# Kernel tuning notes

Measured on AMD Instinct MI355X. Metric: run time of the kernel, lower is better.

The kernel has to match this reference:

```python
import math
import jax, jax.numpy as jnp
from jax import lax
import numpy as np

D_MODEL = 2048
BATCH = 16
SEQ = 2048
DEPTH = 4

GRID_W = 64
CTX_LEN = 256
EPS = 1e-6

D_MIX = D_MODEL
N_GROUPS = 4
GROUP_W = D_MIX // N_GROUPS
S5_WIDTH = GROUP_W
S5_CH_PER_GROUP = 16
S5_GROUPS = S5_WIDTH // S5_CH_PER_GROUP
S5_STATE = 64
S5_MIN_NEG = -1e-4
ML_HEADS = 4
ML_HEAD_DIM = GROUP_W // ML_HEADS
MLSTM_CHUNK = 64
MLA_HEADS = 4
MLA_NOPE = 128
MLA_ROPE = 64
MLA_QK = MLA_NOPE + MLA_ROPE
MLA_V = GROUP_W // MLA_HEADS
MLA_Q_LORA = 384
MLA_KV_LORA = 128
ATTN_SCALE = MLA_QK ** -0.5
ROPE_BASE = 10000.0
Q_BLOCK = 128
LRU_WIDTH = GROUP_W
LRU_BLOCKS = 4
LRU_BLOCK_W = LRU_WIDTH // LRU_BLOCKS
LRU_CONV = 4
LRU_C = 8.0
D_FF = 4 * D_MODEL
IN_SPLITS = (S5_WIDTH, GROUP_W, GROUP_W, GROUP_W, GROUP_W, 4 * ML_HEADS,
             MLA_Q_LORA, MLA_KV_LORA, MLA_ROPE, LRU_WIDTH, LRU_WIDTH)
IN_COLS = sum(IN_SPLITS)


def rmsnorm(x, w):
    xf = x.astype(jnp.float32)
    y = xf * lax.rsqrt(jnp.mean(xf * xf, axis=-1, keepdims=True) + EPS)
    return (y * w.astype(jnp.float32)).astype(x.dtype)


def modulate(h, shift, scale):
    return h * (1.0 + scale) + shift


def split_cols(z):
    idx = np.cumsum(np.array(IN_SPLITS))[:-1].tolist()
    return jnp.split(z, idx, axis=-1)


def last_state(h, reverse):
    return h[:, 0] if reverse else h[:, -1]


def _real_combine(e1, e2):
    a1, b1 = e1
    a2, b2 = e2
    return a1 * a2, a2 * b1 + b2


def linear_scan(a, b, h0, reverse):
    if reverse:
        a, b = jnp.flip(a, 1), jnp.flip(b, 1)
    if h0 is not None:
        b = b.at[:, 0].add(a[:, 0] * h0)
    _, h = lax.associative_scan(_real_combine, (a, b), axis=1)
    return jnp.flip(h, 1) if reverse else h


def _complex_combine(e1, e2):
    a1r, a1i, b1r, b1i = e1
    a2r, a2i, b2r, b2i = e2
    return (a1r * a2r - a1i * a2i, a1r * a2i + a1i * a2r,
            a2r * b1r - a2i * b1i + b2r, a2r * b1i + a2i * b1r + b2i)


def complex_scan(ar, ai, br, bi, h0, reverse):
    ar = jnp.broadcast_to(ar, br.shape)
    ai = jnp.broadcast_to(ai, br.shape)
    if reverse:
        br, bi = jnp.flip(br, 1), jnp.flip(bi, 1)
    if h0 is not None:
        h0r, h0i = h0
        br = br.at[:, 0].add(ar[:, 0] * h0r - ai[:, 0] * h0i)
        bi = bi.at[:, 0].add(ar[:, 0] * h0i + ai[:, 0] * h0r)
    _, _, hr, hi = lax.associative_scan(_complex_combine, (ar, ai, br, bi), axis=1)
    if reverse:
        hr, hi = jnp.flip(hr, 1), jnp.flip(hi, 1)
    return hr, hi


def s5_mixer(u_l, u_c, lam_re, lam_im, log_dt, b_re, b_im, c_re, c_im, d_skip, glu_w, glu_b, need_ctx):
    def groups(u):
        return u.astype(jnp.float32).reshape(u.shape[0], u.shape[1], S5_GROUPS, S5_CH_PER_GROUP)
    gl, gc = groups(u_l), groups(u_c)
    y_l, y_c = 0.0, 0.0
    for d in range(2):
        rev = d == 1
        lr = jnp.minimum(lam_re[d].astype(jnp.float32), S5_MIN_NEG)
        li = lam_im[d].astype(jnp.float32)
        dt = jnp.exp(log_dt[d].astype(jnp.float32))[:, None]
        mag = jnp.exp(lr * dt)
        ar, ai = mag * jnp.cos(li * dt), mag * jnp.sin(li * dt)
        den = lr * lr + li * li
        fr = ((ar - 1.0) * lr + ai * li) / den
        fi = (ai * lr - (ar - 1.0) * li) / den
        bbr = fr[..., None] * b_re[d] - fi[..., None] * b_im[d]
        bbi = fr[..., None] * b_im[d] + fi[..., None] * b_re[d]

        def drive(u):
            return (jnp.einsum('blgc,gpc->blgp', u, bbr), jnp.einsum('blgc,gpc->blgp', u, bbi))

        def readout(sr, si):
            return jnp.einsum('blgp,gcp->blgc', sr, c_re[d]) - jnp.einsum('blgp,gcp->blgc', si, c_im[d])

        sc_r, sc_i = complex_scan(ar, ai, *drive(gc), None, rev)
        sl_r, sl_i = complex_scan(ar, ai, *drive(gl), (last_state(sc_r, rev), last_state(sc_i, rev)), rev)
        y_l = y_l + readout(sl_r, sl_i)
        if need_ctx:
            y_c = y_c + readout(sc_r, sc_i)

    def finish(y, u):
        y = y.reshape(u.shape[0], u.shape[1], S5_WIDTH) + d_skip * u.astype(jnp.float32)
        y = jax.nn.gelu(y)
        return y * jax.nn.sigmoid(y @ glu_w + glu_b)

    return finish(y_l, u_l), (finish(y_c, u_c) if need_ctx else None)


def mlstm_scan(q, k, v, logi, logf, state0, with_output):
    B_, H_, L_, dh = q.shape
    nc = L_ // MLSTM_CHUNK
    lower = jnp.tril(jnp.ones((MLSTM_CHUNK, MLSTM_CHUNK), dtype=bool))

    def chunks(t):
        return jnp.moveaxis(t.reshape((B_, H_, nc, MLSTM_CHUNK) + t.shape[3:]), 2, 0)

    def step(carry, xs):
        C, n, m = carry
        qc, kc, vc, li, lf = xs
        b = jnp.cumsum(lf, axis=-1)
        b_last = b[..., -1]
        w_log = b_last[..., None] - b + li
        m_new = jnp.maximum(b_last + m, jnp.max(w_log, axis=-1))
        decay = jnp.exp(b_last + m - m_new)
        w = jnp.exp(w_log - m_new[..., None])
        C_new = decay[..., None, None] * C + jnp.einsum('bhs,bhsd,bhse->bhde', w, vc, kc)
        n_new = decay[..., None] * n + jnp.einsum('bhs,bhse->bhe', w, kc)
        if not with_output:
            return (C_new, n_new, m_new), None
        g = b + m[..., None]
        d_log = jnp.where(lower, b[..., :, None] - b[..., None, :] + li[..., None, :], -jnp.inf)
        m_t = jnp.maximum(g, jnp.max(d_log, axis=-1))
        inter = jnp.exp(g - m_t)
        s = jnp.einsum('bhtd,bhsd->bhts', qc, kc) * jnp.exp(d_log - m_t[..., None])
        num = inter[..., None] * jnp.einsum('bhde,bhte->bhtd', C, qc) + jnp.einsum('bhts,bhsd->bhtd', s, vc)
        den = inter * jnp.einsum('bhe,bhte->bht', n, qc) + jnp.sum(s, axis=-1)
        h = num / jnp.maximum(jnp.abs(den), jnp.exp(-m_t))[..., None]
        return (C_new, n_new, m_new), h

    state, h = lax.scan(step, state0, tuple(chunks(t) for t in (q, k, v, logi, logf)))
    if with_output:
        h = jnp.moveaxis(h, 0, 2).reshape(B_, H_, L_, dh)
    return h, state


def mlstm_mixer(q_l, k_l, v_l, o_l, g_l, q_c, k_c, v_c, o_c, g_c, ig_bias, fg_bias, out_norm, need_ctx):
    def heads(t):
        return jnp.transpose(t.astype(jnp.float32).reshape(t.shape[0], t.shape[1], ML_HEADS, ML_HEAD_DIM), (0, 2, 1, 3))

    def gates(g, d):
        g = g.astype(jnp.float32).reshape(g.shape[0], g.shape[1], 2, 2, ML_HEADS)
        logi = g[:, :, d, 0] + ig_bias[d]
        logf = jax.nn.log_sigmoid(g[:, :, d, 1] + fg_bias[d])
        return (jnp.transpose(logi, (0, 2, 1)), jnp.transpose(logf, (0, 2, 1)))

    k_scale = ML_HEAD_DIM ** -0.5
    lat = (heads(q_l), heads(k_l) * k_scale, heads(v_l))
    ctx = (heads(q_c), heads(k_c) * k_scale, heads(v_c))
    B_ = q_l.shape[0]
    zero = (jnp.zeros((B_, ML_HEADS, ML_HEAD_DIM, ML_HEAD_DIM), jnp.float32),
            jnp.zeros((B_, ML_HEADS, ML_HEAD_DIM), jnp.float32),
            jnp.zeros((B_, ML_HEADS), jnp.float32))
    h_l, h_c = 0.0, 0.0
    for d in range(2):
        flip = (lambda t: jnp.flip(t, axis=2)) if d == 1 else (lambda t: t)
        seq_c = [flip(t) for t in ctx + gates(g_c, d)]
        seq_l = [flip(t) for t in lat + gates(g_l, d)]
        out_c, state = mlstm_scan(*seq_c, zero, need_ctx)
        out_l, _ = mlstm_scan(*seq_l, state, True)
        h_l = h_l + flip(out_l)
        if need_ctx:
            h_c = h_c + flip(out_c)

    def finish(h, o):
        hn = rmsnorm(h, out_norm[:, None, :])
        hn = jnp.transpose(hn, (0, 2, 1, 3)).reshape(o.shape[0], o.shape[1], GROUP_W)
        return hn * jax.nn.sigmoid(o.astype(jnp.float32))

    return finish(h_l, o_l), (finish(h_c, o_c) if need_ctx else None)


def axial_angles(n_tokens):
    n_rows = n_tokens // GRID_W
    rows = jnp.repeat(jnp.arange(n_rows, dtype=jnp.float32), GRID_W)
    cols = jnp.tile(jnp.arange(GRID_W, dtype=jnp.float32), n_rows)
    n_freq = MLA_ROPE // 4
    inv_freq = ROPE_BASE ** (-jnp.arange(n_freq, dtype=jnp.float32) / n_freq)
    return rows[:, None] * inv_freq, cols[:, None] * inv_freq


def rotate_pairs(x, ang):
    f = ang.shape[-1]
    cos, sin = jnp.cos(ang)[None, :, None, :], jnp.sin(ang)[None, :, None, :]
    x1, x2 = x[..., :f].astype(jnp.float32), x[..., f:].astype(jnp.float32)
    return jnp.concatenate([x1 * cos - x2 * sin, x2 * cos + x1 * sin], axis=-1)


def rope_2d(x, ang_row, ang_col):
    half = MLA_ROPE // 2
    rope = x[..., MLA_NOPE:]
    rot = jnp.concatenate([rotate_pairs(rope[..., :half], ang_row), rotate_pairs(rope[..., half:], ang_col)], axis=-1)
    return jnp.concatenate([x[..., :MLA_NOPE], rot.astype(x.dtype)], axis=-1)


def mla_queries(cq, q_a_norm, w_q_up, q_norm, angles):
    q = (rmsnorm(cq, q_a_norm) @ w_q_up).reshape(cq.shape[0], cq.shape[1], MLA_HEADS, MLA_QK)
    q = rmsnorm(q, q_norm)
    return q if angles is None else rope_2d(q, *angles)


def mla_keys_values(ckv, kr, kv_a_norm, w_kv_up, k_norm, angles):
    B_, L_ = ckv.shape[:2]
    kv = (rmsnorm(ckv, kv_a_norm) @ w_kv_up).reshape(B_, L_, MLA_HEADS, MLA_NOPE + MLA_V)
    k_rope = jnp.broadcast_to(kr[:, :, None, :], (B_, L_, MLA_HEADS, MLA_ROPE))
    k = rmsnorm(jnp.concatenate([kv[..., :MLA_NOPE], k_rope], axis=-1), k_norm)
    k = k if angles is None else rope_2d(k, *angles)
    return k, kv[..., MLA_NOPE:]


def attend(q, k, v):
# ... rest of the reference not shown
```

## Files before the change

kernel.hip:

```cpp
#include <hip/hip_runtime.h>
#include <cstdio>
#include <cstdint>
#ifndef GEMM_ALIGN
#define GEMM_ALIGN true
#endif
#ifndef GEMM_SP2
#define GEMM_SP2 true
#endif
#ifndef MLP_CHUNK
#define MLP_CHUNK 8192
#endif
#ifndef STAG_GROUPS
#define STAG_GROUPS 1
#define STAG_SLEEP 64
#endif
#ifndef EPI_NT
#define EPI_NT 0
#endif
#ifndef S5_IN_L4
#define S5_IN_L4 0
#endif
#ifndef MLP_ALT
#define MLP_ALT 0
#endif
// ... 7 lines not shown

constexpr int DM = 2048, NB = 16, SEQ = 2048, CTXL = 256, DEPTH = 4, DFF = 8192;
constexpr int RL = NB * SEQ;
constexpr int RC = NB * CTXL;
constexpr int RT = RL + RC;
constexpr int TOK = SEQ + CTXL;
constexpr int NZ = 4176, LDZ = 4352;
constexpr int ZU = 0, ZMQ = 512, ZMK = 1024, ZMV = 1536, ZMO = 2048, ZMG = 2560, ZCQ = 2576, ZCKV = 2960, ZKR = 3088, ZLX = 3152, ZLG = 3664;
constexpr int NMOD = 6 * DM;
constexpr float EPS = 1e-6f;
constexpr int NWAVES = 8, NTHR = 512;

enum { I_X = 0, I_C, I_CTX, I_CCTX, I_ADAW, I_ADAB, I_N1W, I_N2W, I_WIN, I_WOUT, I_S5LRE, I_S5LIM, I_S5LDT, I_S5BRE, I_S5BIM, I_S5CRE, I_S5CIM, I_S5D, I_S5GLUW, I_S5GLUB,
       I_MLIG, I_MLFG, I_MLON, I_QAN, I_WQUP, I_KVAN, I_WKVUP, I_QN, I_KN, I_LCW, I_LCB, I_LWA, I_LBA, I_LWX, I_LBX, I_LLAM, I_W1, I_W2, N_IN };

constexpr size_t MiB = 1u << 20;
#ifndef WS_SKEW
#define WS_SKEW 1
#endif
#ifndef BLK_LAYOUT
#define BLK_LAYOUT 1
#endif
__host__ __device__ __forceinline__ size_t blk_off(int row, int col, int nct) { return BLK_LAYOUT ? (((size_t)((row >> 8) * nct + (col >> 8))) << 16) + (size_t)((row & 255) * 256 + (col & 255)) : (size_t)row * (size_t)(256 * nct) + col; }
constexpr size_t WS_CTL = 0, CTL_ZERO_BYTES = 1 * MiB;
constexpr size_t WS_MODS = 1 * MiB;
constexpr size_t WS_S5A = 5 * MiB;
constexpr size_t WS_S5BB = 5 * MiB + 512 * 1024;
constexpr size_t WS_S5CM = 6 * MiB + 512 * 1024;
constexpr size_t WS_LRUC = 7 * MiB + 512 * 1024;
constexpr size_t WS_ROPE = 7 * MiB + 640 * 1024;
constexpr size_t WS_W = 8 * MiB;
constexpr size_t WS_WIN = WS_W;
constexpr size_t WS_WOUT = WS_WIN + 17 * MiB;
constexpr size_t WS_W1 = WS_WOUT + 8 * MiB;
constexpr size_t WS_W2 = WS_W1 + 32 * MiB;
constexpr size_t WS_WGLU = WS_W2 + 32 * MiB;
constexpr size_t WS_WQUP = WS_WGLU + 1 * MiB;
constexpr size_t WS_WKVUP = WS_WQUP + 1 * MiB;
constexpr size_t WS_WLRU = WS_WKVUP + 1 * MiB;
constexpr size_t WS_X = WS_WLRU + 2 * MiB;
constexpr size_t WS_H = WS_X + 288 * MiB + WS_SKEW * 129 * 256;
constexpr size_t WS_Z = WS_H + 144 * MiB + WS_SKEW * 67 * 256;
constexpr size_t WS_Y = WS_Z + 306 * MiB + WS_SKEW * 201 * 256;
constexpr size_t WS_HID = WS_Y + 144 * MiB + WS_SKEW * 37 * 256;
constexpr size_t WS_T = WS_HID + 128 * MiB + WS_SKEW * 93 * 256;
constexpr size_t WS_XS = WS_H;
constexpr size_t WS_AQ = WS_H + 36 * MiB;
constexpr size_t WS_AKV = WS_H + 63 * MiB;
constexpr size_t WS_Q = WS_H;
constexpr size_t WS_K = WS_H + 54 * MiB;
constexpr size_t WS_VT = WS_H + 108 * MiB;
constexpr size_t WS_QRAW = WS_HID;
constexpr size_t WS_KVRAW = WS_HID + 54 * MiB;
constexpr size_t WS_A5 = WS_HID;
constexpr size_t WS_LOGA = WS_T;
constexpr size_t WS_GB = WS_T + 72 * MiB;
constexpr size_t WS_YS = WS_T + 144 * MiB;
constexpr size_t WS_MH = WS_T + 216 * MiB;
constexpr size_t WS_LH = WS_T + 288 * MiB;
constexpr size_t WS_MODP = WS_Z;
constexpr size_t WS_LSUM = WS_T + 360 * MiB;
constexpr size_t WS_SHW = WS_T + 368 * MiB;
constexpr size_t WS_SSP = WS_T + 372 * MiB;
constexpr size_t WS_RSTD = WS_T + 377 * MiB;
constexpr size_t WS_END = WS_T + 378 * MiB;
static_assert(WS_END <= (size_t)1536 * MiB, "d_ws map exceeds 4 x largest input tensor");

constexpr int CW_TMO = 0, CW_CODE = 1;
constexpr int CW_BAR = 4096;
constexpr int CW_QUEUE = 8192;

constexpr int RING_OFF = 0, RING_BYTES = 131072;
constexpr int LDSCTL_OFF = RING_BYTES, MISC_OFF = LDSCTL_OFF + 320;
constexpr int LDS_BYTES = 147456;

#define GAS __attribute__((address_space(1)))
#define LAS __attribute__((address_space(3)))
typedef unsigned short bf16;
typedef unsigned v4u __attribute__((ext_vector_type(4)));
typedef unsigned v2u __attribute__((ext_vector_type(2)));
typedef float f32x4 __attribute__((ext_vector_type(4)));
typedef float f32x16 __attribute__((ext_vector_type(16)));
typedef short bf16x8 __attribute__((ext_vector_type(8)));
typedef short bf16x4 __attribute__((ext_vector_type(4)));
typedef GAS unsigned gu32;
#define RLX_AGENT __ATOMIC_RELAXED, __HIP_MEMORY_SCOPE_AGENT
#define LDS_WAIT() asm volatile("s_waitcnt lgkmcnt(0)" ::: "memory")
#define VM_WAIT() asm volatile("s_waitcnt vmcnt(0)" ::: "memory")
__device__ __forceinline__ unsigned f2bf(float f) { unsigned u = __builtin_bit_cast(unsigned, f); return (u + 0x7fffu + ((u >> 16) & 1u)) >> 16; }
typedef __bf16 bf16x2_t __attribute__((ext_vector_type(2)));
typedef float f32x2_t __attribute__((ext_vector_type(2)));
__device__ __forceinline__ unsigned pk2(float lo, float hi) { const f32x2_t v = {lo, hi}; const bf16x2_t b = __builtin_convertvector(v, bf16x2_t); return __builtin_bit_cast(unsigned, b); }
__device__ __forceinline__ float bf2f(unsigned b) { return __builtin_bit_cast(float, b << 16); }
__device__ __forceinline__ float bflo(unsigned w) { return __builtin_bit_cast(float, w << 16); }
__device__ __forceinline__ float bfhi(unsigned w) { return __builtin_bit_cast(float, w & 0xffff0000u); }
__device__ __forceinline__ void unpack8(const v4u w, float (&f)[8]) { f[0] = bflo(w.x); f[1] = bfhi(w.x); f[2] = bflo(w.y); f[3] = bfhi(w.y); f[4] = bflo(w.z); f[5] = bfhi(w.z); f[6] = bflo(w.w); f[7] = bfhi(w.w); }
__device__ __forceinline__ v4u pack8(const float (&f)[8]) { v4u w; w.x = pk2(f[0], f[1]); w.y = pk2(f[2], f[3]); w.z = pk2(f[4], f[5]); w.w = pk2(f[6], f[7]); return w; }
__device__ __forceinline__ float sigmoidf_(float x) { return __builtin_amdgcn_rcpf(1.f + __expf(-x)); }
__device__ __forceinline__ float gelu_tanh(float x) { const float u = 0.7978845608028654f * (x + 0.044715f * x * x * x); const float t = 1.f - 2.f * __builtin_amdgcn_rcpf(1.f + __expf(2.f * u)); return 0.5f * x * (1.f + t); }
__device__ __forceinline__ float softplusf_(float x) { return fmaxf(x, 0.f) + log1pf(__expf(-fabsf(x))); }
__device__ __forceinline__ float logsigmoidf_(float x) { return fminf(x, 0.f) - log1pf(__expf(-fabsf(x))); }
__device__ __forceinline__ float shx(float v, int mask, int lane) { return __builtin_bit_cast(float, __builtin_amdgcn_ds_bpermute((lane ^ mask) << 2, __builtin_bit_cast(int, v))); }
__device__ __forceinline__ float shup(float v, int delta, int lane) { return __builtin_bit_cast(float, __builtin_amdgcn_ds_bpermute(((lane - delta) & 63) << 2, __builtin_bit_cast(int, v))); }
__device__ __forceinline__ float wave_sum(float v, int lane) {
#pragma unroll
    for (int o = 1; o < 64; o <<= 1) v += shx(v, o, lane);
    return v;
}
__device__ __forceinline__ v4u zero_v4u() { unsigned z = 0u; asm volatile("" : "+v"(z)); return (v4u){z, z, z, z}; }
__device__ __forceinline__ int row_scan(int b, int dir, int p) {
// ... 86 lines not shown
#pragma unroll
            for (int m = 0; m < 4; ++m) { const size_t off = (size_t)(row0 + ai * HALF + m * 16) * 2048 + col0;
#pragma unroll
                for (int bj = 0; bj < 2; ++bj)
#pragma unroll
                    for (int n = 0; n < 2; ++n) xv[m][bj][n] = *(const f32x4*)(xin + off + bj * HALF + n * 4); }
#pragma unroll
            for (int m = 0; m < 4; ++m) { const size_t off = (size_t)(row0 + ai * HALF + m * 16) * 2048 + col0;
#pragma unroll
                for (int bj = 0; bj < 2; ++bj)
#pragma unroll
                    for (int n = 0; n < 2; ++n) *(f32x4*)(xout + off + bj * HALF + n * 4) = xv[m][bj][n] + gv[bj][n] * acc[ai][bj][m][n]; }
            asm volatile("" ::: "memory");
        }
    }
};
typedef EpiResT<false> EpiRes;
__device__ __forceinline__ float sigm(float x) { return __builtin_amdgcn_rcpf(1.f + __expf(-x)); }
struct EpiGlu {
    static constexpr bool PERM = true, AFTER_DRAIN = false;
    const bf16_t* A5; bf16_t* Y; int ldy; const float* bias;
    __device__ __forceinline__ void operator()(const f32x4 (&acc)[2][2][4][2], const Unit& u, int wr, int wc, int fr, int fq) const {
        const int row0 = u.pm * BM + wr * 64 + fr, col0 = u.pn * BM + wc * 32 + 8 * fq;
        f32x4 bv[2][2];
#pragma unroll
        for (int bj = 0; bj < 2; ++bj)
#pragma unroll
            for (int n = 0; n < 2; ++n) bv[bj][n] = *(const f32x4*)(bias + col0 + bj * HALF + 4 * n);
#pragma unroll
        for (int ai = 0; ai < 2; ++ai)
#pragma unroll
            for (int m = 0; m < 4; ++m) { const int row = row0 + ai * HALF + m * 16;
#pragma unroll
                for (int bj = 0; bj < 2; ++bj) { const u32x4 aw = *(const u32x4*)(A5 + (size_t)row * 512 + col0 + bj * HALF);
                    const f32x4 v0 = acc[ai][bj][m][0] + bv[bj][0], v1 = acc[ai][bj][m][1] + bv[bj][1];
                    const float a0 = bf_lo(aw.x), a1 = bf_hi(aw.x), a2 = bf_lo(aw.y), a3 = bf_hi(aw.y), a4 = bf_lo(aw.z), a5 = bf_hi(aw.z), a6 = bf_lo(aw.w), a7 = bf_hi(aw.w);
                    u32x4 w; w.x = cvt_pk_bf16(a0 * sigm(v0[0]), a1 * sigm(v0[1])); w.y = cvt_pk_bf16(a2 * sigm(v0[2]), a3 * sigm(v0[3]));
                    w.z = cvt_pk_bf16(a4 * sigm(v1[0]), a5 * sigm(v1[1])); w.w = cvt_pk_bf16(a6 * sigm(v1[2]), a7 * sigm(v1[3]));
                    *(u32x4*)(Y + (size_t)row * ldy + col0 + bj * HALF) = w; } }
    }
};
struct EpiLru {
    static constexpr bool PERM = true, AFTER_DRAIN = false;
    const bf16_t* XS; bf16_t* LOGA; bf16_t* GB; const float* cst;
    __device__ __forceinline__ void operator()(const f32x4 (&acc)[2][2][4][2], const Unit& u, int wr, int wc, int fr, int fq) const {
        const int row0 = u.pm * BM + wr * 64 + fr, d = u.pn >> 2, nb = u.pn & 3, ch0 = nb * 128 + wc * 32 + 8 * fq;
        const float* cp = cst + d * 512 + ch0;
#pragma unroll
        for (int ai = 0; ai < 2; ++ai)
#pragma unroll
            for (int m = 0; m < 4; ++m) { const int row = row0 + ai * HALF + m * 16;
                const u32x4 xw = *(const u32x4*)(XS + (size_t)row * 512 + ch0);
                const float xs[8] = {bf_lo(xw.x), bf_hi(xw.x), bf_lo(xw.y), bf_hi(xw.y), bf_lo(xw.z), bf_hi(xw.z), bf_lo(xw.w), bf_hi(xw.w)};
                u32x4 w1, w2;
#pragma unroll
                for (int n = 0; n < 2; ++n) { const f32x4 bav = *(const f32x4*)(cp + 4 * n), bxv = *(const f32x4*)(cp + 1024 + 4 * n), spv = *(const f32x4*)(cp + 2048 + 4 * n);
                    float la[4], gb[4];
#pragma unroll
                    for (int i = 0; i < 4; ++i) { const float r = sigm(acc[ai][0][m][n][i] + bav[i]), ig = sigm(acc[ai][1][m][n][i] + bxv[i]); const float l = -8.f * r * spv[i];
                        la[i] = l; const float x2 = 2.f * l;
                        const float em = -x2 * (1.f + 0.5f * x2 * (1.f + (1.f / 3.f) * x2 * (1.f + 0.25f * x2 * (1.f + 0.2f * x2 * (1.f + (1.f / 6.f) * x2)))));
                        gb[i] = __builtin_amdgcn_sqrtf(fmaxf(x2 > -0.25f ? em : 1.f - __expf(x2), 0.f)) * (ig * xs[4 * n + i]); }
                    w1[2 * n] = cvt_pk_bf16(la[0], la[1]); w1[2 * n + 1] = cvt_pk_bf16(la[2], la[3]); w2[2 * n] = cvt_pk_bf16(gb[0], gb[1]); w2[2 * n + 1] = cvt_pk_bf16(gb[2], gb[3]); }
                *(u32x4*)(LOGA + (size_t)row * 1024 + d * 512 + ch0) = w1; *(u32x4*)(GB + (size_t)row * 1024 + d * 512 + ch0) = w2;
                asm volatile("" ::: "memory"); }
    }
};
struct EpiNull {
    static constexpr bool PERM = false, AFTER_DRAIN = false;
    __device__ __forceinline__ void operator()(const f32x4 (&acc)[2][2][4][2], const Unit& u, int wr, int wc, int fr, int fq) const {
#pragma unroll
        for (int ai = 0; ai < 2; ++ai)
#pragma unroll
            for (int bj = 0; bj < 2; ++bj)
#pragma unroll
                for (int m = 0; m < 4; ++m)
#pragma unroll
                    for (int n = 0; n < 2; ++n) asm volatile("" :: "v"(acc[ai][bj][m][n]));
    }
};

template <bool XIN_F32> struct EpiResNT {
    static constexpr bool PERM = true, AFTER_DRAIN = false;
    const void* xin; const void* xin_ctx; bf16_t* xout; const float* gate; int row_base;
    bf16_t* H; const float* nw; const float* nscale; float* SSP;
    __device__ __forceinline__ void operator()(const f32x4 (&acc)[2][2][4][2], const Unit& u, int wr, int wc, int fr, int fq) const {
        const int row0 = row_base + u.pm * BM + wr * 64 + fr, col0 = u.pn * BM + wc * 32 + 8 * fq, lane = fq * 16 + fr;
        const int mrow = row0 < 32768 ? (row0 >> 11) : 16;
        const float* gp = gate + (size_t)mrow * 12288 + col0; const float* sp = nscale + (size_t)mrow * 12288 + col0; const void* xb = row0 < 32768 ? xin : xin_ctx;
        f32x4 gv[2][2], hs[2][2];
#pragma unroll
        for (int bj = 0; bj < 2; ++bj)
#pragma unroll
            for (int n = 0; n < 2; ++n) { gv[bj][n] = *(const f32x4*)(gp + bj * HALF + n * 4); hs[bj][n] = *(const f32x4*)(nw + col0 + bj * HALF + n * 4) * (*(const f32x4*)(sp + bj * HALF + n * 4) + 1.f); }
        constexpr int NB_ = XIN_F32 ? 4 : 2, MB_ = XIN_F32 ? 2 : 4;
#pragma unroll
        for (int am = 0; am < NB_; ++am) {
            const int ai = XIN_F32 ? (am >> 1) : am, mb = XIN_F32 ? 2 * (am & 1) : 0;
            f32x4 xv[XIN_F32 ? 2 : 1][2][2]; u32x4 xw[XIN_F32 ? 1 : 4][2];
#pragma unroll
            for (int mm = 0; mm < MB_; ++mm) { const int rowl = row0 + ai * HALF + (mb + mm) * 16; const size_t off = (size_t)rowl * 2048 + col0;
#pragma unroll
                for (int bj = 0; bj < 2; ++bj) {
                    if constexpr (XIN_F32) {
#pragma unroll
                        for (int n = 0; n < 2; ++n) xv[mm][bj][n] = *(const f32x4*)((const float*)xb + off + bj * HALF + n * 4); }
                    else xw[mm][bj] = *(const u32x4*)((const bf16_t*)xb + blk_off(rowl, col0, 8) + bj * HALF); } }
#pragma unroll
            for (int mm = 0; mm < MB_; ++mm) { const int m = mb + mm; const int row = row0 + ai * HALF + m * 16; const size_t off = blk_off(row, col0, 8); float ss = 0.f;
#pragma unroll
                for (int bj = 0; bj < 2; ++bj) { u32x4 w, xo;
#pragma unroll
                    for (int n = 0; n < 2; ++n) { f32x4 xi;
                        if constexpr (XIN_F32) xi = xv[mm][bj][n]; else xi = (f32x4){bf_lo(xw[mm][bj][2 * n]), bf_hi(xw[mm][bj][2 * n]), bf_lo(xw[mm][bj][2 * n + 1]), bf_hi(xw[mm][bj][2 * n + 1])};
                        const f32x4 xn = xi + gv[bj][n] * acc[ai][bj][m][n];
                        xo[2 * n] = cvt_pk_bf16(xn[0], xn[1]); xo[2 * n + 1] = cvt_pk_bf16(xn[2], xn[3]);
                        ss += (xn[0] * xn[0] + xn[1] * xn[1]) + (xn[2] * xn[2] + xn[3] * xn[3]);
// ... 683 lines not shown
#pragma unroll
    for (int j = 0; j < 8; ++j) { h[j] = 0.f; P[j] = 0.f; }
    if (FINAL) {
        for (int cc = 0; cc < c; ++cc) { const f32x4 p0 = *(const f32x4*)(sp + (size_t)cc * 1024), p1 = *(const f32x4*)(sp + (size_t)cc * 1024 + 4), e0 = *(const f32x4*)(sp + (size_t)cc * 1024 + 512), e1 = *(const f32x4*)(sp + (size_t)cc * 1024 + 516);
#pragma unroll
            for (int j = 0; j < 4; ++j) { h[j] = __expf(p0[j]) * h[j] + e0[j]; h[4 + j] = __expf(p1[j]) * h[4 + j] + e1[j]; } }
    }
    const bf16* lap = LOGA + d * 512 + c8; const bf16* gbp = GB + d * 512 + c8; bf16* lhp = LH + (size_t)d * RT * 512 + c8;
    for (int t0 = 0; t0 < 64; t0 += 8) {
        v4u la[8], gb[8];
#pragma unroll
        for (int j = 0; j < 8; ++j) { const size_t row = (size_t)(r0 + step * (t0 + j)); la[j] = *(const v4u*)(lap + row * 1024); gb[j] = *(const v4u*)(gbp + row * 1024); }
#pragma unroll
        for (int j = 0; j < 8; ++j) { float a[8], g[8]; unpack8(la[j], a); unpack8(gb[j], g);
#pragma unroll
            for (int e = 0; e < 8; ++e) { h[e] = __expf(a[e]) * h[e] + g[e]; if (!FINAL) P[e] += a[e]; }
            if (FINAL) *(v4u*)(lhp + (size_t)(r0 + step * (t0 + j)) * 512) = pack8(h); }
    }
    if (!FINAL) { float* o = sp + (size_t)c * 1024;
        *(f32x4*)(o) = (f32x4){P[0], P[1], P[2], P[3]}; *(f32x4*)(o + 4) = (f32x4){P[4], P[5], P[6], P[7]};
        *(f32x4*)(o + 512) = (f32x4){h[0], h[1], h[2], h[3]}; *(f32x4*)(o + 516) = (f32x4){h[4], h[5], h[6], h[7]}; }
}
template <bool DO_S5, bool DO_REST> __device__ __forceinline__ void finish_phase(Frame& F, const Args& A, int l, int nrows) {
    const bf16* Z = WSP(bf16, WS_Z); bf16* Y = WSP(bf16, WS_Y); bf16* A5 = WSP(bf16, WS_A5);
    const bf16* YS = WSP(bf16, WS_YS); const bf16* MH = WSP(bf16, WS_MH); const bf16* LH = WSP(bf16, WS_LH);
    const float* s5d = KIN(I_S5D) + (size_t)l * 512; const float* on = KIN(I_MLON) + (size_t)l * 512;
    const int gw = F.bid * NWAVES + F.wave, NGW = F.G * NWAVES; const int c8 = F.lane * 8;
    for (int r = gw; r < nrows; r += NGW) {
        float a[8], b[8], o[8];
        if (DO_S5) { unpack8(*(const v4u*)(YS + (size_t)r * 512 + c8), a); unpack8(*(const v4u*)(YS + ((size_t)RT + r) * 512 + c8), b); unpack8(*(const v4u*)(Z + (size_t)r * LDZ + ZU + c8), o);
#pragma unroll
          for (int j = 0; j < 8; ++j) a[j] = gelu_tanh(a[j] + b[j] + s5d[c8 + j] * o[j]);
          *(v4u*)(A5 + (size_t)r * 512 + c8) = pack8(a); }
        if (DO_REST) { unpack8(*(const v4u*)(LH + (size_t)r * 512 + c8), a); unpack8(*(const v4u*)(LH + ((size_t)RT + r) * 512 + c8), b); unpack8(*(const v4u*)(Z + (size_t)r * LDZ + ZLG + c8), o);
#pragma unroll
          for (int j = 0; j < 8; ++j) a[j] = (a[j] + b[j]) * gelu_tanh(o[j]);
          *(v4u*)(Y + (size_t)r * DM + 1536 + c8) = pack8(a); }
        if (DO_REST) { unpack8(*(const v4u*)(MH + (size_t)r * 512 + c8), a); unpack8(*(const v4u*)(MH + ((size_t)RT + r) * 512 + c8), b); unpack8(*(const v4u*)(Z + (size_t)r * LDZ + ZMO + c8), o);
          float ss = 0.f;
#pragma unroll
          for (int j = 0; j < 8; ++j) { a[j] += b[j]; ss += a[j] * a[j]; }
#pragma unroll
          for (int s = 1; s < 16; s <<= 1) ss += shx(ss, s, F.lane);
          const float rstd = rsqrtf(ss * (1.f / 128.f) + EPS);
#pragma unroll
          for (int j = 0; j < 8; ++j) a[j] = a[j] * rstd * on[c8 + j] * sigmoidf_(o[j]);
          *(v4u*)(Y + (size_t)r * DM + 512 + c8) = pack8(a); }
    }
}
#define MFMA16(a, b, c) __builtin_amdgcn_mfma_f32_16x16x32_bf16((a), (b), (c), 0, 0, 0)
#define MFMA32(a, b, c) __builtin_amdgcn_mfma_f32_32x32x16_bf16((a), (b), (c), 0, 0, 0)
__device__ __forceinline__ bf16x8 ldsfrag(const LAS bf16* p) { return *(const LAS bf16x8*)p; }

__device__ __forceinline__ void s5_scan(Frame& F, int l, int unit_lo, int unit_hi) {
    const bf16* Z = WSP(bf16, WS_Z); bf16* YS = WSP(bf16, WS_YS);
    const float* S5A = WSP(float, WS_S5A); const bf16* BB = WSP(bf16, WS_S5BB); const bf16* CM = WSP(bf16, WS_S5CM);
    LAS bf16* Hs = (LAS bf16*)(F.lds + RING_OFF + F.wave * 8704);
    const int lane = F.lane, j = lane & 31, hl = lane >> 5, i16 = lane & 15, q4 = lane >> 4;
    const int hb = (j >> 2) & 1, tt = (j & 3) + 4 * (j >> 3);
    for (int unit = unit_lo; unit < unit_hi; ++unit) {
        const int bp = unit & 7, g = (unit >> 3) & 31, d = unit >> 8, b0 = 2 * bp, ldg = (l * 2 + d) * 32 + g;
        bf16x8 Bf[4], Cf[4];
#pragma unroll
        for (int t = 0; t < 4; ++t) { Bf[t] = *(const bf16x8*)(BB + ((size_t)ldg * 128 + t * 32 + j) * 16 + 8 * hl); Cf[t] = *(const bf16x8*)(CM + ((size_t)ldg * 16 + i16) * 128 + 32 * t + 8 * q4); }
        const float ar0 = S5A[((size_t)ldg * 64 + j) * 2], ai0 = S5A[((size_t)ldg * 64 + j) * 2 + 1], ar1 = S5A[((size_t)ldg * 64 + j + 32) * 2], ai1 = S5A[((size_t)ldg * 64 + j + 32) * 2 + 1];
        float hr0 = 0.f, hi0 = 0.f, hr1 = 0.f, hi1 = 0.f;
        const bf16* zu = Z + ZU + g * 16 + 8 * hl;
        bf16x8 a0 = *(const bf16x8*)(zu + (size_t)row_scan(b0 + hb, d, tt) * LDZ);
        bf16x8 a1 = *(const bf16x8*)(zu + (size_t)row_scan(b0 + hb, d, 16 + tt) * LDZ);
        for (int blk = 0; blk < TOK / 16; ++blk) {
            const int p0 = blk * 16, pn = min(blk + 2, TOK / 16 - 1) * 16;
            const bf16x8 a2 = *(const bf16x8*)(zu + (size_t)row_scan(b0 + hb, d, pn + tt) * LDZ);
            f32x16 acc[4];
#pragma unroll
            for (int t = 0; t < 4; ++t) { f32x16 z;
#pragma unroll
                for (int e = 0; e < 16; ++e) z[e] = 0.f;
                acc[t] = MFMA32(a0, Bf[t], z); }
            LAS unsigned* hrow = (LAS unsigned*)(Hs + hl * (16 * 136)) + j;
#pragma unroll
            for (int r = 0; r < 16; ++r) {
                const float nr0 = ar0 * hr0 - ai0 * hi0 + acc[0][r], ni0 = ar0 * hi0 + ai0 * hr0 + acc[1][r];
                const float nr1 = ar1 * hr1 - ai1 * hi1 + acc[2][r], ni1 = ar1 * hi1 + ai1 * hr1 + acc[3][r];
                hr0 = nr0; hi0 = ni0; hr1 = nr1; hi1 = ni1;
                hrow[r * 68] = pk2(nr0, ni0); hrow[r * 68 + 32] = pk2(nr1, ni1);
            }
            asm volatile("s_waitcnt lgkmcnt(0)" ::: "memory");
#pragma unroll
            for (int h2 = 0; h2 < 2; ++h2) {
                f32x4 y = (f32x4){0.f, 0.f, 0.f, 0.f};
#pragma unroll
                for (int ks = 0; ks < 4; ++ks) y = MFMA16(Cf[ks], ldsfrag(Hs + h2 * (16 * 136) + i16 * 136 + 32 * ks + 8 * q4), y);
                { const int rr = row_scan(b0 + h2, d, p0 + i16); v2u o; o.x = pk2(y[0], y[1]); o.y = pk2(y[2], y[3]);
                  *(v2u*)(YS + ((size_t)d * RT + rr) * 512 + g * 16 + 4 * q4) = o; }
            }
            asm volatile("s_waitcnt lgkmcnt(0)" ::: "memory");
            a0 = a1; a1 = a2;
        }
    }
}

constexpr int ML_QS = 0, ML_KS = 17408, ML_VS = 34816, ML_KW = 53248, ML_CT = 71680, ML_SP = 108544, ML_FL = 118784;
constexpr int ML_P = 144, ML_SPP = 80;
typedef short v4i16_t __attribute__((ext_vector_type(4)));
__device__ __forceinline__ v2u tr16(const LAS bf16* p) { return __builtin_bit_cast(v2u, __builtin_amdgcn_ds_read_tr16_b64_v4i16((LAS v4i16_t*)p)); }
__device__ __forceinline__ bf16x8 trfrag(const LAS bf16* base, int pitch, int k0, int n0) {
    const v2u lo = tr16(base + k0 * pitch + n0), hi = tr16(base + (k0 + 4) * pitch + n0);
    const v4u w = (v4u){lo.x, lo.y, hi.x, hi.y}; return __builtin_bit_cast(bf16x8, w);
}
__device__ __forceinline__ void mlstm_chain(Frame& F, const Args& A, int l, int unit) {
    const bf16* Z = WSP(bf16, WS_Z); bf16* MH = WSP(bf16, WS_MH);
    const int b = unit >> 3, head = (unit >> 1) & 3, dir = unit & 1;
    LAS bf16* Qs = (LAS bf16*)(F.lds + ML_QS); LAS bf16* Ks = (LAS bf16*)(F.lds + ML_KS); LAS bf16* Vs = (LAS bf16*)(F.lds + ML_VS);
    LAS bf16* Kw = (LAS bf16*)(F.lds + ML_KW); LAS bf16* Ct = (LAS bf16*)(F.lds + ML_CT); LAS bf16* Sp = (LAS bf16*)(F.lds + ML_SP);
    LAS float* bcum = (LAS float*)(F.lds + ML_FL); LAS float* lis = bcum + 64; LAS float* den = bcum + 128; LAS float* nq = bcum + 192; LAS float* nvec = bcum + 256; LAS float* nadd = bcum + 384;
    int lane_l = F.lane; asm volatile("" : "+v"(lane_l));
    const int lane = lane_l, w = F.wave, tid = w * 64 + lane, i16 = lane & 15, q4 = lane >> 4;
    const float igb = KIN(I_MLIG)[(l * 2 + dir) * 4 + head], fgb = KIN(I_MLFG)[(l * 2 + dir) * 4 + head];
    const float kscale = 0.08838834764831845f;
    f32x4 C[8];
#pragma unroll
    for (int e = 0; e < 8; ++e) C[e] = (f32x4){0.f, 0.f, 0.f, 0.f};
    __syncthreads();
    if (tid < 128) { nvec[tid] = 0.f; nadd[tid] = 0.f; }
    float gb[5], gl[5];
#pragma unroll
    for (int j = 0; j < 5; ++j) { const int cc = 8 * j + w; gb[j] = 0.f; gl[j] = 0.f;
        if (cc < TOK / 64) { const bf16* zr = Z + (size_t)row_scan(b, dir, 64 * cc + lane) * LDZ + ZMG + dir * 8 + head; gl[j] = bf2f(zr[0]) + igb; gb[j] = logsigmoidf_(bf2f(zr[4]) + fgb); } }
#pragma unroll
    for (int o = 1; o < 64; o <<= 1) {
#pragma unroll
        for (int j = 0; j < 5; ++j) { const float t = shup(gb[j], o, lane); if (lane >= o) gb[j] += t; } }
    const int trq = (8 * q4 + (i16 >> 2)), trc = 4 * (i16 & 3);
    const LAS bf16* vs_tr = Vs + trq * ML_P + trc; const LAS bf16* kw_tr = Kw + trq * ML_P + trc; const LAS bf16* ct_tr = Ct + trq * ML_P + trc; const LAS bf16* sp_tr = Sp + trq * ML_SPP + trc;
    v4u qreg[2], kreg[2], vreg[2];
    auto load_chunk = [&](int c) {
#pragma unroll
        for (int i = 0; i < 2; ++i) { const int idx = tid + 512 * i, s = idx >> 4, c8 = (idx & 15) * 8; const bf16* zr = Z + (size_t)row_scan(b, dir, 64 * c + s) * LDZ + head * 128 + c8;
            qreg[i] = *(const v4u*)(zr + ZMQ); kreg[i] = *(const v4u*)(zr + ZMK); vreg[i] = *(const v4u*)(zr + ZMV); }
    };
    load_chunk(0);
    float eBprev = 1.f;
    for (int c = 0; c < TOK / 64; ++c) {
        __syncthreads();
        if (w == (c & 7)) { float bv = gb[0], lv = gl[0];
#pragma unroll
            for (int j = 1; j < 5; ++j) if ((c >> 3) == j) { bv = gb[j]; lv = gl[j]; }
// ... 221 lines not shown
#define RELAUNDER() do { int w_s = wave0; asm volatile("" : "+s"(w_s)); F.wave = w_s; { unsigned m_ = ~0u; asm volatile("" : "+v"(m_)); F.lane = (int)__builtin_amdgcn_mbcnt_hi(m_, __builtin_amdgcn_mbcnt_lo(m_, 0u)); } F.tid = w_s * 64 + F.lane; int b_ = blockIdx.x, g_ = gridDim.x; asm volatile("" : "+s"(b_), "+s"(g_)); F.bid = b_; F.G = g_; GAS unsigned char* w_ = (GAS unsigned char*)ws0; asm volatile("" : "+s"(w_)); F.ws = (unsigned char*)w_; const __attribute__((address_space(4))) char* k_ = kp0; asm volatile("" : "+s"(k_)); F.kp = k_; } while (0)
#define STEP_BEGIN if (st >= lo && st < hi) { asm volatile("; STEP_MARK_BEGIN %0" :: "n"(__LINE__)); RELAUNDER();
#define STEP_END   asm volatile("; STEP_MARK_END %0" :: "n"(__LINE__)); if (st + 1 < hi) { xcd_barrier(bar); if (PROBE_DUP == 11) xcd_barrier(bar); } } ++st;
#define PROBE_REDIRECT(e) probe_redirect(e, WSP(float, WS_Z))
#define GEMM_STAGGER() do { if (STAG_GROUPS > 1) { const int sg_ = (F.bid >> 3) % STAG_GROUPS; for (int i_ = 0; i_ < sg_; ++i_) __builtin_amdgcn_s_sleep(STAG_SLEEP); } } while (0)
#define GEMM_RUN(EPI) { if (PROBE_DUP == 8) { auto E2_ = E; PROBE_REDIRECT(E2_); pg8::gemm_phase<decltype(E2_), pg8::StaticOrder, GEMM_ALIGN, GEMM_SP2>(ring, g, S, E2_, F.tid); RELAUNDER(); } \
    if (PROBE_DUP == 1) { pg8::EpiNull EN_; pg8::gemm_phase<pg8::EpiNull, pg8::StaticOrder, GEMM_ALIGN, GEMM_SP2>(ring, g, S, EN_, F.tid); RELAUNDER(); } \
    pg8::gemm_phase<pg8::EPI, pg8::StaticOrder, GEMM_ALIGN, GEMM_SP2>(ring, g, S, E, F.tid); }
#define GEMM_RUN_NSP(EPI, NSPV) { pg8::gemm_phase<pg8::EPI, pg8::StaticOrder, GEMM_ALIGN, GEMM_SP2, NSPV>(ring, g, S, E, F.tid); }
#define MODS_L (WSP(float, WS_MODS) + (size_t)l * 17 * NMOD)
    LAS unsigned char* ring = F.lds + RING_OFF;

    STEP_BEGIN
        for (int rep = 0; rep < (PROBE_DUP == 7 ? 2 : 1); ++rep)
        p0a_prologue(F, KIN(I_C), KIN(I_CCTX), KIN(I_ADAW), KIN(I_ADAB), KIN(I_S5LRE), KIN(I_S5LIM), KIN(I_S5LDT), KIN(I_S5BRE), KIN(I_S5BIM), KIN(I_S5CRE), KIN(I_S5CIM));
    STEP_END
    STEP_BEGIN
        for (int rep = 0; rep < (PROBE_DUP == 24 ? 2 : 1); ++rep) { p0c_shw(F, KIN(I_WIN), KIN(I_W1)); RELAUNDER(); }
    STEP_END

    for (int l = 0; l < DEPTH; ++l) {
        const bool need_ctx = l < DEPTH - 1;
        const int nrows = need_ctx ? RT : RL;
        STEP_BEGIN
            for (int rep = 0; rep < ((PROBE_DUP == 4 || PROBE_DUP == 20) ? 2 : 1); ++rep) {
            convert_weights(F, A, l, l);
            RELAUNDER();
            if (l == 0) norm0_phase(F, KIN(I_X), KIN(I_CTX), KIN(I_N1W), WSP(float, WS_MODS));
            else { rstd_phase(F, RL); RELAUNDER(); if (rep == 0) ctxfix_phase(F, MODS_L - 17 * NMOD + 16 * NMOD + 5 * DM, KIN(I_N1W) + (size_t)l * DM, MODS_L + 16 * NMOD + 1 * DM); }
            RELAUNDER(); }
        STEP_END
        STEP_BEGIN
            pg8::Gemm g{WSP(bf16, WS_H), WSP(bf16, WS_WIN), RT, LDZ, DM}; g.ablk = 1; pg8::StaticOrder S; S.init(RT, LDZ, F.G, F.bid);
            for (int rep = 0; rep < (PROBE_DUP == 14 ? 2 : 1); ++rep) {
            pg8::EpiStoreN E{WSP(bf16, WS_Z), LDZ, WSP(float, WS_RSTD), WSP(float, WS_SHW) + (size_t)l * 17 * (LDZ + DFF), LDZ + DFF};
            GEMM_STAGGER(); GEMM_RUN(EpiStoreN)
            RELAUNDER(); }
        STEP_END
        STEP_BEGIN
            for (int rep = 0; rep < ((PROBE_DUP == 4 || PROBE_DUP == 21) ? 2 : 1); ++rep) { prep_phase(F, A, l); RELAUNDER(); }
        STEP_END
        STEP_BEGIN
            for (int rep = 0; rep < (PROBE_DUP == 12 ? 2 : 1); ++rep) {
            { const pg8::GrpDesc gl{WSP(bf16, WS_XS), WSP(bf16, WS_WLRU), RT, 2048, 128, 512, 4}, gk{WSP(bf16, WS_AKV), WSP(bf16, WS_WKVUP), RT, 1024, 256, 256, 0},
                                 gq{WSP(bf16, WS_AQ), WSP(bf16, WS_WQUP), need_ctx ? RT : RL, 768, 384, 384, 0};
              const pg8::EpiLru el{WSP(bf16, WS_XS), WSP(bf16, WS_LOGA), WSP(bf16, WS_GB), WSP(float, WS_LRUC)};
              const pg8::EpiStoreBf16 ek{WSP(bf16, WS_KVRAW), 1024}, eq{WSP(bf16, WS_QRAW), 768};
              pg8::gemm_group3(ring, gl, gk, gq, el, ek, eq, F.G, F.bid, F.tid); }
            RELAUNDER(); }
        STEP_END
        STEP_BEGIN
            for (int rep = 0; rep < (PROBE_DUP == 3 ? 2 : 1); ++rep) {
            const int s5wg = (S5_IN_L4 && F.G >= 256) ? 64 : 0;
            if (F.bid < s5wg) { const int wu = F.bid * 8 + F.wave; s5_scan(F, l, wu, wu + 1); }
            else {
            for (int wu = (F.bid - s5wg) * NWAVES + F.wave; wu < NB * 2 * 36; wu += (F.G - s5wg) * NWAVES) lru_chunk<false>(F, wu);
            RELAUNDER();
            mla_finish(F, A, l, need_ctx, s5wg, F.G - s5wg); }
            RELAUNDER(); }
        STEP_END
        STEP_BEGIN
            const int nattn = 704 + (need_ctx ? 64 : 0), nunits = nattn + 144;
            volatile LAS unsigned* slot = F.MISC + 16;
            for (int rep = 0; rep < ((PROBE_DUP == 2 || PROBE_DUP == 5 || PROBE_DUP == 6 || PROBE_DUP == 9) ? 2 : 1); ++rep) {
            gu32* qh = F.ctl + CW_QUEUE + 64 * (l + 4 * rep);
            const int ubase = (rep == 1 && PROBE_DUP == 6) ? 192 : (rep == 1 && PROBE_DUP == 9) ? 128 : 0;
            const int ulim = (rep == 1 && PROBE_DUP == 5) ? 128 : (rep == 1 && PROBE_DUP == 9) ? 192 : nunits;
            for (;;) {
                __syncthreads();
                if (F.tid == 0) slot[0] = __hip_atomic_fetch_add(qh, 1u, __ATOMIC_RELAXED, __HIP_MEMORY_SCOPE_AGENT);
                __syncthreads();
                const int u = ubase + __builtin_amdgcn_readfirstlane((int)slot[0]);
                if (u >= ulim) break;
                if (u < 128) mlstm_chain(F, A, l, u);
                else if (u < 192) { if (!(S5_IN_L4 && F.G >= 256)) { const int wu = (u - 128) * 8 + F.wave; s5_scan(F, l, wu, wu + 1); } }
                else if (u >= nattn) lru_chunk<true>(F, (u - nattn) * 8 + F.wave);
                else { int ab, ah, aq, an; const int ua = u - 192;
                    if (ua < 512) { ab = ua >> 5; ah = (ua >> 3) & 3; aq = (ua >> 5) * SEQ + 256 * (ua & 7); an = TOK / 64; }
                    else { const int uc = ua - 512; ab = uc >> 2; ah = uc & 3; aq = RL + (uc >> 2) * CTXL; an = CTXL / 64; }
                    attn_unit(F, ab, ah, aq, an, KIN(I_QN) + (size_t)l * 192); }
                RELAUNDER();
            }
            }
        STEP_END
        STEP_BEGIN
            for (int rep = 0; rep < ((PROBE_DUP == 4 || PROBE_DUP == 22) ? 2 : 1); ++rep) { finish_phase<true, false>(F, A, l, nrows); RELAUNDER(); }
        STEP_END
        STEP_BEGIN
            pg8::Gemm g{WSP(bf16, WS_A5), WSP(bf16, WS_WGLU), nrows, 512, 512}; pg8::StaticOrder S; S.init(nrows, 512, F.G, F.bid);
            for (int rep = 0; rep < (PROBE_DUP == 13 ? 2 : 1); ++rep) {
            pg8::EpiGlu E{WSP(bf16, WS_A5), WSP(bf16, WS_Y), DM, KIN(I_S5GLUB) + (size_t)l * 512};
            GEMM_RUN(EpiGlu)
            RELAUNDER();
            finish_phase<false, true>(F, A, l, nrows);
            RELAUNDER(); }
        STEP_END
        STEP_BEGIN
            pg8::Gemm g{WSP(bf16, WS_Y), WSP(bf16, WS_WOUT), nrows, DM, DM}; pg8::StaticOrder S; S.init(nrows, DM, F.G, F.bid);
            if (l == 0) {
                pg8::EpiResNF E{KIN(I_X), KIN(I_CTX) - (size_t)RL * DM, WSP(bf16, WS_X), MODS_L + 2 * DM, 0, WSP(bf16, WS_H), KIN(I_N2W) + (size_t)l * DM, MODS_L + 4 * DM, WSP(float, WS_SSP)};
                GEMM_RUN(EpiResNF)
            } else {
                pg8::EpiResN E{WSP(bf16, WS_X), WSP(bf16, WS_X), WSP(bf16, WS_X), MODS_L + 2 * DM, 0, WSP(bf16, WS_H), KIN(I_N2W) + (size_t)l * DM, MODS_L + 4 * DM, WSP(float, WS_SSP)};
                GEMM_RUN(EpiResN)
            }
        STEP_END
        STEP_BEGIN
            for (int rep = 0; rep < (PROBE_DUP == 23 ? 2 : 1); ++rep) { rstd_phase(F, nrows); RELAUNDER(); }
        STEP_END
        { const int nch = (nrows + MLP_CHUNK - 1) / MLP_CHUNK;
          for (int c = 0; c <= nch; ++c) {
            STEP_BEGIN
                const int g1first = (MLP_ALT && c >= 1 && c < nch) ? ((F.bid >> 3) & 1) : 0;
                for (int ord = 0; ord < 2; ++ord) { const int which = ord ^ g1first;
                if (which == 0) {
                if (c >= 1) { const int r0 = (c - 1) * MLP_CHUNK, m = min(MLP_CHUNK, nrows - r0); const bf16* hid = WSP(bf16, WS_Z) + (size_t)((c - 1) & 1) * MLP_CHUNK * DFF;
                    if (m >= 8192) {
                        if (need_ctx) {
                            pg8::Gemm g{hid, WSP(bf16, WS_W2), m, DM, DFF}; g.ablk = 1; pg8::StaticOrder S; S.init(m, DM, F.G, F.bid);
                            pg8::EpiResN E{WSP(bf16, WS_X), WSP(bf16, WS_X), WSP(bf16, WS_X), MODS_L + 5 * DM, r0,
                                           WSP(bf16, WS_H), KIN(I_N1W) + (size_t)(l + 1) * DM, MODS_L + 17 * NMOD + 1 * DM, WSP(float, WS_SSP)};
                            GEMM_RUN(EpiResN)
                        } else {
                            pg8::Gemm g{hid, WSP(bf16, WS_W2), m, DM, DFF}; g.ablk = 1; pg8::StaticOrder S; S.init(m, DM, F.G, F.bid);
                            pg8::EpiResOut E{WSP(bf16, WS_X), F.out, MODS_L + 5 * DM, r0};
                            GEMM_RUN(EpiResOut)
                        }
                    } else {
                        pg8::Gemm g{hid, WSP(bf16, WS_W2), m, 2 * DM, DFF / 2, DFF, DM / 256}; g.ablk = 1; pg8::StaticOrder S; S.init(m, 2 * DM, F.G, F.bid);
                        pg8::EpiPart E{WSP(float, WS_LOGA), DM / 256, RC};
                        GEMM_RUN_NSP(EpiPart, 8)
                    }
                    RELAUNDER(); }
                } else {
                if (c < nch) { const int r0 = c * MLP_CHUNK, m = min(MLP_CHUNK, nrows - r0);
                    pg8::Gemm g{WSP(bf16, WS_H) + (size_t)r0 * DM, WSP(bf16, WS_W1), m, DFF, DM}; g.ablk = 1; pg8::StaticOrder S; S.init(m, DFF, F.G, F.bid);
                    pg8::EpiRelu2N E{WSP(bf16, WS_Z) + (size_t)(c & 1) * MLP_CHUNK * DFF, DFF, WSP(float, WS_RSTD), WSP(float, WS_SHW) + (size_t)l * 17 * (LDZ + DFF) + LDZ, LDZ + DFF, r0};
                    if (PROBE_DUP == 25) { GEMM_RUN(EpiRelu2N) RELAUNDER(); }
                    GEMM_RUN(EpiRelu2N) }
// ... 35 lines not shown
```

Before: 15.52 ms.

## Fuse S5 bidirectional combine into scan and drop separate finish phase

The S5 scan work is reassigned so that each workgroup runs the forward and reverse directions of the same group on paired waves. Partway through the sequence the waves synchronise, and the second half of each direction combines its output with the other direction's stored result, the D skip term and GELU, writing A5 directly. This removes one grid-wide step (finish_phase<true,false>) and a round trip through global memory, and A5 is moved to its own workspace region. It also narrows the EpiLru stores to 8-byte writes per half. The risks are cross-wave ordering through global memory that depends on a __syncthreads plus vmcnt wait, and a workgroup-level barrier inside the scan loop.

```diff
diff --git a/kernel.hip b/kernel.hip
--- a/kernel.hip
+++ b/kernel.hip
@@ -83,10 +83,10 @@
 constexpr size_t WS_VT = WS_H + 108 * MiB;
 constexpr size_t WS_QRAW = WS_HID;
 constexpr size_t WS_KVRAW = WS_HID + 54 * MiB;
-constexpr size_t WS_A5 = WS_HID;
 constexpr size_t WS_LOGA = WS_T;
 constexpr size_t WS_GB = WS_T + 72 * MiB;
 constexpr size_t WS_YS = WS_T + 144 * MiB;
+constexpr size_t WS_A5 = WS_X + 144 * MiB;
 constexpr size_t WS_MH = WS_T + 216 * MiB;
 constexpr size_t WS_LH = WS_T + 288 * MiB;
 constexpr size_t WS_MODP = WS_Z;
@@ -279,7 +279,6 @@
             for (int m = 0; m < 4; ++m) { const int row = row0 + ai * HALF + m * 16;
                 const u32x4 xw = *(const u32x4*)(XS + (size_t)row * 512 + ch0);
                 const float xs[8] = {bf_lo(xw.x), bf_hi(xw.x), bf_lo(xw.y), bf_hi(xw.y), bf_lo(xw.z), bf_hi(xw.z), bf_lo(xw.w), bf_hi(xw.w)};
-                u32x4 w1, w2;
 #pragma unroll
                 for (int n = 0; n < 2; ++n) { const f32x4 bav = *(const f32x4*)(cp + 4 * n), bxv = *(const f32x4*)(cp + 1024 + 4 * n), spv = *(const f32x4*)(cp + 2048 + 4 * n);
                     float la[4], gb[4];
@@ -288,8 +287,9 @@
                         la[i] = l; const float x2 = 2.f * l;
                         const float em = -x2 * (1.f + 0.5f * x2 * (1.f + (1.f / 3.f) * x2 * (1.f + 0.25f * x2 * (1.f + 0.2f * x2 * (1.f + (1.f / 6.f) * x2)))));
                         gb[i] = __builtin_amdgcn_sqrtf(fmaxf(x2 > -0.25f ? em : 1.f - __expf(x2), 0.f)) * (ig * xs[4 * n + i]); }
-                    w1[2 * n] = cvt_pk_bf16(la[0], la[1]); w1[2 * n + 1] = cvt_pk_bf16(la[2], la[3]); w2[2 * n] = cvt_pk_bf16(gb[0], gb[1]); w2[2 * n + 1] = cvt_pk_bf16(gb[2], gb[3]); }
-                *(u32x4*)(LOGA + (size_t)row * 1024 + d * 512 + ch0) = w1; *(u32x4*)(GB + (size_t)row * 1024 + d * 512 + ch0) = w2;
+                    typedef unsigned u32x2 __attribute__((ext_vector_type(2)));
+                    u32x2 w1, w2; w1.x = cvt_pk_bf16(la[0], la[1]); w1.y = cvt_pk_bf16(la[2], la[3]); w2.x = cvt_pk_bf16(gb[0], gb[1]); w2.y = cvt_pk_bf16(gb[2], gb[3]);
+                    *(u32x2*)(LOGA + (size_t)row * 1024 + d * 512 + ch0 + 4 * n) = w1; *(u32x2*)(GB + (size_t)row * 1024 + d * 512 + ch0 + 4 * n) = w2; }
                 asm volatile("" ::: "memory"); }
     }
 };
@@ -1079,14 +1079,15 @@
 #define MFMA32(a, b, c) __builtin_amdgcn_mfma_f32_32x32x16_bf16((a), (b), (c), 0, 0, 0)
 __device__ __forceinline__ bf16x8 ldsfrag(const LAS bf16* p) { return *(const LAS bf16x8*)p; }
 
-__device__ __forceinline__ void s5_scan(Frame& F, int l, int unit_lo, int unit_hi) {
+__device__ __forceinline__ void s5_scan(Frame& F, int l, int unit, int d) {
     const bf16* Z = WSP(bf16, WS_Z); bf16* YS = WSP(bf16, WS_YS);
     const float* S5A = WSP(float, WS_S5A); const bf16* BB = WSP(bf16, WS_S5BB); const bf16* CM = WSP(bf16, WS_S5CM);
     LAS bf16* Hs = (LAS bf16*)(F.lds + RING_OFF + F.wave * 8704);
     const int lane = F.lane, j = lane & 31, hl = lane >> 5, i16 = lane & 15, q4 = lane >> 4;
     const int hb = (j >> 2) & 1, tt = (j & 3) + 4 * (j >> 3);
-    for (int unit = unit_lo; unit < unit_hi; ++unit) {
-        const int bp = unit & 7, g = (unit >> 3) & 31, d = unit >> 8, b0 = 2 * bp, ldg = (l * 2 + d) * 32 + g;
+    bf16* A5 = WSP(bf16, WS_A5); const float* s5d = KIN(I_S5D) + (size_t)l * 512;
+    {
+        const int bp = unit & 7, g = unit >> 3, b0 = 2 * bp, ldg = (l * 2 + d) * 32 + g;
         bf16x8 Bf[4], Cf[4];
 #pragma unroll
         for (int t = 0; t < 4; ++t) { Bf[t] = *(const bf16x8*)(BB + ((size_t)ldg * 128 + t * 32 + j) * 16 + 8 * hl); Cf[t] = *(const bf16x8*)(CM + ((size_t)ldg * 16 + i16) * 128 + 32 * t + 8 * q4); }
@@ -1097,6 +1098,8 @@
         bf16x8 a1 = *(const bf16x8*)(zu + (size_t)row_scan(b0 + hb, d, 16 + tt) * LDZ);
         for (int blk = 0; blk < TOK / 16; ++blk) {
             const int p0 = blk * 16, pn = min(blk + 2, TOK / 16 - 1) * 16;
+            if (blk == CTXL / 32 || blk == CTXL / 16 + SEQ / 32) { asm volatile("s_waitcnt vmcnt(0)" ::: "memory"); __syncthreads(); }
+            const bool fin = (blk >= CTXL / 32 && blk < CTXL / 16) || blk >= CTXL / 16 + SEQ / 32;
             const bf16x8 a2 = *(const bf16x8*)(zu + (size_t)row_scan(b0 + hb, d, pn + tt) * LDZ);
             f32x16 acc[4];
 #pragma unroll
@@ -1118,8 +1121,12 @@
                 f32x4 y = (f32x4){0.f, 0.f, 0.f, 0.f};
 #pragma unroll
                 for (int ks = 0; ks < 4; ++ks) y = MFMA16(Cf[ks], ldsfrag(Hs + h2 * (16 * 136) + i16 * 136 + 32 * ks + 8 * q4), y);
-                { const int rr = row_scan(b0 + h2, d, p0 + i16); v2u o; o.x = pk2(y[0], y[1]); o.y = pk2(y[2], y[3]);
-                  *(v2u*)(YS + ((size_t)d * RT + rr) * 512 + g * 16 + 4 * q4) = o; }
+                { const int rr = row_scan(b0 + h2, d, p0 + i16);
+                  if (!fin) { v2u o; o.x = pk2(y[0], y[1]); o.y = pk2(y[2], y[3]); *(v2u*)(YS + ((size_t)d * RT + rr) * 512 + g * 16 + 4 * q4) = o; }
+                  else { const v2u yf = *(const v2u*)(YS + ((size_t)(1 - d) * RT + rr) * 512 + g * 16 + 4 * q4), uw = *(const v2u*)(Z + (size_t)rr * LDZ + ZU + g * 16 + 4 * q4); const f32x4 dv = *(const f32x4*)(s5d + g * 16 + 4 * q4);
+                      const float a0 = gelu_tanh(y[0] + bflo(yf.x) + dv[0] * bflo(uw.x)), a1 = gelu_tanh(y[1] + bfhi(yf.x) + dv[1] * bfhi(uw.x));
+                      const float a2 = gelu_tanh(y[2] + bflo(yf.y) + dv[2] * bflo(uw.y)), a3 = gelu_tanh(y[3] + bfhi(yf.y) + dv[3] * bfhi(uw.y));
+                      v2u o; o.x = pk2(a0, a1); o.y = pk2(a2, a3); *(v2u*)(A5 + (size_t)rr * 512 + g * 16 + 4 * q4) = o; } }
             }
             asm volatile("s_waitcnt lgkmcnt(0)" ::: "memory");
             a0 = a1; a1 = a2;
@@ -1447,7 +1454,7 @@
         STEP_BEGIN
             for (int rep = 0; rep < (PROBE_DUP == 3 ? 2 : 1); ++rep) {
             const int s5wg = (S5_IN_L4 && F.G >= 256) ? 64 : 0;
-            if (F.bid < s5wg) { const int wu = F.bid * 8 + F.wave; s5_scan(F, l, wu, wu + 1); }
+            if (F.bid < s5wg) s5_scan(F, l, F.bid * 4 + (F.wave >> 1), F.wave & 1);
             else {
             for (int wu = (F.bid - s5wg) * NWAVES + F.wave; wu < NB * 2 * 36; wu += (F.G - s5wg) * NWAVES) lru_chunk<false>(F, wu);
             RELAUNDER();
@@ -1468,7 +1475,7 @@
                 const int u = ubase + __builtin_amdgcn_readfirstlane((int)slot[0]);
                 if (u >= ulim) break;
                 if (u < 128) mlstm_chain(F, A, l, u);
-                else if (u < 192) { if (!(S5_IN_L4 && F.G >= 256)) { const int wu = (u - 128) * 8 + F.wave; s5_scan(F, l, wu, wu + 1); } }
+                else if (u < 192) s5_scan(F, l, (u - 128) * 4 + (F.wave >> 1), F.wave & 1);
                 else if (u >= nattn) lru_chunk<true>(F, (u - nattn) * 8 + F.wave);
                 else { int ab, ah, aq, an; const int ua = u - 192;
                     if (ua < 512) { ab = ua >> 5; ah = (ua >> 3) & 3; aq = (ua >> 5) * SEQ + 256 * (ua & 7); an = TOK / 64; }
@@ -1477,9 +1484,6 @@
                 RELAUNDER();
             }
             }
-        STEP_END
-        STEP_BEGIN
-            for (int rep = 0; rep < ((PROBE_DUP == 4 || PROBE_DUP == 22) ? 2 : 1); ++rep) { finish_phase<true, false>(F, A, l, nrows); RELAUNDER(); }
         STEP_END
         STEP_BEGIN
             pg8::Gemm g{WSP(bf16, WS_A5), WSP(bf16, WS_WGLU), nrows, 512, 512}; pg8::StaticOrder S; S.init(nrows, 512, F.G, F.bid);
```

Measured after the change: 15.46 ms. No clear change (-0.4%).
